# Kernel tuning notes

Measured on AMD Instinct MI355X. Metric: run time of the kernel, lower is better.

Reference implementation:

```python
import math
import jax
import jax.numpy as jnp
from jax import lax

D_MODEL = 2048
BATCH = 1
SEQ = 8192
DEPTH = 2

CTX_LEN = 256
N_EVEN = (DEPTH + 1) // 2
N_ODD = DEPTH // 2
RMS_EPS = 1e-6
N_MOD = 6

HY_WIDTH = D_MODEL // 2
HY_ORDER = 2
HY_CONV_W = 3
HY_EMB = 33
HY_BANDS = (HY_EMB - 1) // 2
HY_FFN = 64
HY_N_FILT = 2 * HY_ORDER * HY_WIDTH
HY_DECAY_TARGET = 1e-2
HY_FAST_PCT = 0.3
HY_SLOW_PCT = 1.5
GM_WIDTH = D_MODEL // 2
GM_CHUNK = 128
GM_HEADS = 8
GM_HEAD_DIM = GM_WIDTH // GM_HEADS
EVEN_PROJ = (HY_ORDER + 1) * HY_WIDTH + 2 * GM_WIDTH
LRU_WIDTH = D_MODEL // 2
LRU_HEADS = 8
LRU_HEAD_DIM = LRU_WIDTH // LRU_HEADS
LRU_CONV_W = 4
LRU_C = 8.0
POOL_WIDTH = D_MODEL // 2
POOL_WINDOWS = (2, 4, 8, 16)
POOL_GROUP = POOL_WIDTH // len(POOL_WINDOWS)
ODD_PROJ = 2 * LRU_WIDTH + POOL_WIDTH
PEER_HEADS = 8
PEER_NKEYS = 128
PEER_N = PEER_NKEYS * PEER_NKEYS
PEER_DKEY = 256
PEER_TOPK = 16
PEER_BLOCK = 128


def rmsnorm(x, g):
    x32 = x.astype(jnp.float32)
    y = x32 * lax.rsqrt(jnp.mean(x32 * x32, axis=-1, keepdims=True) + RMS_EPS)
    return y.astype(x.dtype) * g


def modulate(x, shift, scale):
    return x * (1 + scale) + shift


def dwconv_centred(x, w, b):
    width = w.shape[0]
    left = (width - 1) // 2
    L = x.shape[1]
    xp = jnp.pad(x, ((0, 0), (left, width - 1 - left), (0, 0)))
    y = b
    for k in range(width):
        y = y + w[k] * xp[:, k:k + L]
    return y


def hyena_filters(L, w1, b1, w2, b2, w3, freq, deltas):
    t = jnp.arange(L, dtype=jnp.float32)
    t_norm = t / max(L - 1, 1)
    bands = jnp.linspace(1e-4, HY_BANDS - 1, HY_BANDS, dtype=jnp.float32)
    ang = (2.0 * math.pi / L) * t[:, None] * bands[None, :]
    feats = jnp.concatenate([t_norm[:, None], jnp.cos(ang), -jnp.sin(ang)], axis=-1)
    h = jnp.sin(freq * (feats @ w1 + b1))
    h = jnp.sin(freq * (h @ w2 + b2))
    h = (h @ w3) * jnp.exp(-t_norm[:, None] * jnp.abs(deltas))
    h = h.astype(jnp.float32).reshape(L, 2, HY_ORDER, HY_WIDTH)
    return h / jnp.sum(jnp.abs(h), axis=(0, 1), keepdims=True)


def long_conv_bidir(u, h_fwd, h_bwd):
    L = u.shape[1]
    k = jnp.concatenate([h_fwd, h_bwd[::-1]], axis=0)
    U = jnp.fft.rfft(u.astype(jnp.float32), n=2 * L, axis=1)
    K = jnp.fft.rfft(k, n=2 * L, axis=0)
    y = jnp.fft.irfft(U * K[None], n=2 * L, axis=1)[:, :L]
    return y.astype(u.dtype)


def even_mixer(h, w_in, conv_w, conv_b, f_w1, f_b1, f_w2, f_b2, f_w3, f_freq, f_deltas, hy_bias,
               gm_norm, gm_ws, gm_bs, w_out):
    B, L, _ = h.shape
    proj = h @ w_in
    za = dwconv_centred(proj[..., :(HY_ORDER + 1) * HY_WIDTH], conv_w, conv_b)
    parts = jnp.split(za, HY_ORDER + 1, axis=-1)
    filt = hyena_filters(L, f_w1, f_b1, f_w2, f_b2, f_w3, f_freq, f_deltas)
    z = parts[0]
    for n in range(HY_ORDER):
        z = parts[n + 1] * (long_conv_bidir(z, filt[:, 0, n], filt[:, 1, n]) + hy_bias[n] * z)
    u, vg = jnp.split(jax.nn.gelu(proj[..., (HY_ORDER + 1) * HY_WIDTH:]), 2, axis=-1)
    vg = rmsnorm(vg, gm_norm).reshape(B, L // GM_CHUNK, GM_CHUNK, GM_HEADS, GM_HEAD_DIM)
    s = jnp.einsum('hpq,bnqhc->bnphc', gm_ws, vg) + gm_bs.T[:, :, None]
    yb = u * s.reshape(B, L, GM_WIDTH)
    return jnp.concatenate([z, yb], axis=-1) @ w_out


def linear_scan(a, b, h0, reverse):
    if reverse:
        b = b.at[:, -1].add(a[:, -1] * h0)
    else:
        b = b.at[:, 0].add(a[:, 0] * h0)

    def combine(e1, e2):
        a1, b1 = e1
        a2, b2 = e2
        return a1 * a2, a2 * b1 + b2

    _, hs = lax.associative_scan(combine, (a, b), reverse=reverse, axis=1)
    return hs


def rglru_direction(xr, w_a, b_a, w_x, b_x, lam, h0, reverse):
    B, L, _ = xr.shape
    x32 = xr.astype(jnp.float32)
    xh = x32.reshape(B, L, LRU_HEADS, LRU_HEAD_DIM)
    r = jax.nn.sigmoid(jnp.einsum('blhi,hij->blhj', xh, w_a).reshape(B, L, LRU_WIDTH) + b_a)
    i = jax.nn.sigmoid(jnp.einsum('blhi,hij->blhj', xh, w_x).reshape(B, L, LRU_WIDTH) + b_x)
    log_a = -LRU_C * r * jax.nn.softplus(-lam)
    a = jnp.exp(log_a)
    b = jnp.sqrt(-jnp.expm1(2.0 * log_a)) * (i * x32)
    return linear_scan(a, b, h0, reverse)


def multiscale_pool(xp, w, b, scale):
    B, L, _ = xp.shape
    t = jnp.arange(L)
    outs = []
    for g, win in enumerate(POOL_WINDOWS):
        xg = xp[..., g * POOL_GROUP:(g + 1) * POOL_GROUP].astype(jnp.float32)
        cs = jnp.concatenate([jnp.zeros((B, 1, POOL_GROUP), jnp.float32), jnp.cumsum(xg, axis=1)], axis=1)
        lo = jnp.clip(t - win // 2, 0, L)
        hi = jnp.clip(t + win // 2, 0, L)
        mean = (cs[:, hi] - cs[:, lo]) / (hi - lo).astype(jnp.float32)[None, :, None]
        outs.append((mean - xg).astype(xp.dtype) @ w[g] + b[g])
    return jnp.concatenate(outs, axis=-1) * scale


def odd_mixer(h, init_f, init_b, w_in, conv_w, conv_b, lru_wa, lru_ba, lru_wx, lru_bx, lru_lam,
              pool_w, pool_b, pool_scale, w_out, with_output):
    proj = h @ w_in
    xr = dwconv_centred(proj[..., LRU_WIDTH:2 * LRU_WIDTH], conv_w, conv_b)
    hf = rglru_direction(xr, lru_wa[0], lru_ba[0], lru_wx[0], lru_bx[0], lru_lam[0], init_f, False)
    hb = rglru_direction(xr, lru_wa[1], lru_ba[1], lru_wx[1], lru_bx[1], lru_lam[1], init_b, True)
    states = (hf[:, -1], hb[:, 0])
    if not with_output:
        return None, states
    yc = jax.nn.gelu(proj[..., :LRU_WIDTH]) * (hf + hb).astype(h.dtype)
    yd = multiscale_pool(proj[..., 2 * LRU_WIDTH:], pool_w, pool_b, pool_scale)
    return jnp.concatenate([yc, yd], axis=-1) @ w_out, states


def peer(h, q_w, sub_keys, u_tab, v_tab):
    B, L, D = h.shape
    T = B * L
    hf = h.reshape(T, D)
    q = (hf @ q_w).reshape(T, PEER_HEADS, 2, PEER_DKEY // 2).astype(jnp.float32)
    s = jnp.einsum('thsk,hsnk->thsn', q, sub_keys.astype(jnp.float32))
    s_top, i_top = lax.top_k(s, PEER_TOPK)
    cand = (s_top[:, :, 0, :, None] + s_top[:, :, 1, None, :]).reshape(T, PEER_HEADS, PEER_TOPK * PEER_TOPK)
    c_top, c_idx = lax.top_k(cand, PEER_TOPK)
    idx_a = jnp.take_along_axis(i_top[:, :, 0], c_idx // PEER_TOPK, axis=-1)
    idx_b = jnp.take_along_axis(i_top[:, :, 1], c_idx % PEER_TOPK, axis=-1)
    expert = idx_a * PEER_NKEYS + idx_b
    gate = jax.nn.softmax(c_top, axis=-1).astype(h.dtype)
    nb = T // PEER_BLOCK

    def block(args):
        xb, eb, gb = args
        act = jax.nn.gelu(jnp.einsum('td,thkd->thk', xb, u_tab[eb]))
        return jnp.einsum('thk,thkd->td', gb * act, v_tab[eb])

    out = lax.map(block, (hf.reshape(nb, PEER_BLOCK, D),
                          expert.reshape(nb, PEER_BLOCK, PEER_HEADS, PEER_TOPK),
                          gate.reshape(nb, PEER_BLOCK, PEER_HEADS, PEER_TOPK)))
    return out.reshape(B, L, D)


def setup_inputs(seed: int = 0) -> dict:
    key = jax.random.key(seed)
    ks = iter(jax.random.split(key, 64))
    D = D_MODEL

    def nrm(shape, scale):
        return scale * jax.random.normal(next(ks), shape, jnp.float32)

    min_decay = math.log(HY_DECAY_TARGET) / HY_SLOW_PCT
    max_decay = math.log(HY_DECAY_TARGET) / HY_FAST_PCT
    deltas = jnp.linspace(min_decay, max_decay, HY_N_FILT, dtype=jnp.float32)[None]
    hy_deltas = deltas * (1.0 + nrm((N_EVEN, HY_N_FILT), 0.05))
    a_pow = jax.random.uniform(next(ks), (N_ODD, 2, LRU_WIDTH), jnp.float32, 0.9, 0.999)
    s_lam = a_pow ** (1.0 / LRU_C)
    lru_lam = jnp.log(s_lam) - jnp.log1p(-s_lam)
    return {
        'x': nrm((BATCH, SEQ, D), 1.0),
        'c': nrm((BATCH, D), 1.0),
        'ctx': nrm((BATCH, CTX_LEN, D), 1.0),
        'c_ctx': nrm((D,), 1.0),
        'ada_w': nrm((DEPTH, D, N_MOD * D), 0.5 * D ** -0.5),
        'ada_b': nrm((DEPTH, N_MOD * D), 0.02),
        'norm_mix': 1.0 + nrm((DEPTH, D), 0.05),
        'norm_ffn': 1.0 + nrm((DEPTH, D), 0.05),
        'norm_final': 1.0 + nrm((D,), 0.05),
        'ev_w_in': nrm((N_EVEN, D, EVEN_PROJ), D ** -0.5),
        'ev_conv_w': nrm((N_EVEN, HY_CONV_W, (HY_ORDER + 1) * HY_WIDTH), HY_CONV_W ** -0.5),
        'ev_conv_b': nrm((N_EVEN, (HY_ORDER + 1) * HY_WIDTH), 0.02),
        'hy_w1': nrm((N_EVEN, HY_EMB, HY_FFN), HY_EMB ** -0.5),
        'hy_b1': nrm((N_EVEN, HY_FFN), 0.1),
        'hy_w2': nrm((N_EVEN, HY_FFN, HY_FFN), HY_FFN ** -0.5),
        'hy_b2': nrm((N_EVEN, HY_FFN), 0.1),
        'hy_w3': nrm((N_EVEN, HY_FFN, HY_N_FILT), HY_FFN ** -0.5),
        'hy_freq': 1.0 + nrm((N_EVEN, HY_FFN), 0.05),
        'hy_deltas': hy_deltas,
        'hy_bias': nrm((N_EVEN, HY_ORDER, HY_WIDTH), 0.5),
        'gm_norm': 1.0 + nrm((N_EVEN, GM_WIDTH), 0.05),
        'gm_ws': nrm((N_EVEN, GM_HEADS, GM_CHUNK, GM_CHUNK), GM_CHUNK ** -0.5),
        'gm_bs': 1.0 + nrm((N_EVEN, GM_HEADS, GM_CHUNK), 0.02),
        'ev_w_out': nrm((N_EVEN, D, D), D ** -0.5),
        'od_w_in': nrm((N_ODD, D, ODD_PROJ), D ** -0.5),
        'od_conv_w': nrm((N_ODD, LRU_CONV_W, LRU_WIDTH), LRU_CONV_W ** -0.5),
        'od_conv_b': nrm((N_ODD, LRU_WIDTH), 0.02),
        'lru_wa': nrm((N_ODD, 2, LRU_HEADS, LRU_HEAD_DIM, LRU_HEAD_DIM), LRU_HEAD_DIM ** -0.5),
        'lru_ba': nrm((N_ODD, 2, LRU_WIDTH), 0.02),
        'lru_wx': nrm((N_ODD, 2, LRU_HEADS, LRU_HEAD_DIM, LRU_HEAD_DIM), LRU_HEAD_DIM ** -0.5),
        'lru_bx': nrm((N_ODD, 2, LRU_WIDTH), 0.02),
        'lru_lam': lru_lam,
        'pool_w': nrm((N_ODD, len(POOL_WINDOWS), POOL_GROUP, POOL_GROUP), POOL_GROUP ** -0.5),
        'pool_b': nrm((N_ODD, len(POOL_WINDOWS), POOL_GROUP), 0.02),
        'pool_scale': 1.0 + nrm((N_ODD, POOL_WIDTH), 0.05),
        'od_w_out': nrm((N_ODD, D, D), D ** -0.5),
        'peer_q': nrm((DEPTH, D, PEER_HEADS * PEER_DKEY), D ** -0.5),
        'peer_keys': nrm((DEPTH, PEER_HEADS, 2, PEER_NKEYS, PEER_DKEY // 2), (PEER_DKEY // 2) ** -0.5),
        'peer_u': nrm((DEPTH, PEER_N, D), D ** -0.5),
        'peer_v': nrm((DEPTH, PEER_N, D), PEER_HEADS ** -0.5),
    }


# ... rest of the reference not shown
```

## Files before the change

### kernel.hip

```cpp
#include <hip/hip_runtime.h>
#include <hip/hip_cooperative_groups.h>
#include <stdint.h>
#include <cstdio>
namespace cg = cooperative_groups;

#ifndef ONE_LAUNCH
#define ONE_LAUNCH 1
#endif

typedef unsigned short bf16_t;
using bf16x8 = __attribute__((ext_vector_type(8))) short;
using f32x4 = __attribute__((ext_vector_type(4))) float;
using u32x4 = __attribute__((ext_vector_type(4))) unsigned int;
using u32x2 = __attribute__((ext_vector_type(2))) unsigned int;
__device__ __forceinline__ u32x4 mk4(unsigned a, unsigned b, unsigned c, unsigned d) { u32x4 r; r.x = a; r.y = b; r.z = c; r.w = d; return r; }
__device__ __forceinline__ u32x2 mk2(unsigned a, unsigned b) { u32x2 r; r.x = a; r.y = b; return r; }

#define TS 8448
#define TX 8192
#define DM 2048
#define NPH 19
#ifndef ONLY_PH
#define ONLY_PH -1
#endif
// ... 667 lines not shown
#pragma unroll
  for (int mi = 0; mi < 2; ++mi)
#pragma unroll
    for (int ni = 0; ni < 8; ++ni) {
      const int c = ni * 16 + (lane & 15);
      const int p0 = 32 * w + 16 * mi + (lane >> 4) * 4;
      const float4 u = *(const float4*)(p.PROJT + (size_t)(3072 + h * 128 + c) * TS + n * 128 + p0);
      const float uu[4] = {u.x, u.y, u.z, u.w};
#pragma unroll
      for (int j = 0; j < 4; ++j) {
        const int pp = p0 + j;
        const float s = acc[mi][ni][j] + p.gm_bs[h * 128 + pp];
        p.ABUF1[(size_t)(n * 128 + pp) * DM + 1024 + h * 128 + c] = f2bf(uu[j] * s);
      }
    }
  __syncthreads();
}

#define BF8(dst, o, q) dst[o + 0] = bflo(q.x); dst[o + 1] = bfhi(q.x); dst[o + 2] = bflo(q.y); dst[o + 3] = bfhi(q.y); \
                       dst[o + 4] = bflo(q.z); dst[o + 5] = bfhi(q.z); dst[o + 6] = bflo(q.w); dst[o + 7] = bfhi(q.w);
template <int LAST>
__device__ __forceinline__ void ph_peer(const P& p, int layer, int ntok, char* smem, int bid, int nb) {
  const int tid = tid_local();
  const int lane = tid & 63, w = tid >> 6;
  int* sExp = (int*)smem + w * 32;
  float* sGate = (float*)(smem + 512) + w * 32;
  uint32_t* LL = (uint32_t*)(smem + 1024) + w * 128;
  float* sPart = (float*)(smem + 4096);
  float* sRed = (float*)(smem + 4096 + 32768);
  const unsigned char* UBl = p.UB + (size_t)layer * 16384 * ROWB;
  const unsigned char* VBl = p.VB + (size_t)layer * 16384 * ROWB;
  const float* SUl = p.SU + layer * 16384;
  const float* SVl = p.SV + layer * 16384;
  const bf16_t* HP = LAST ? p.ABUF1 : p.ABUF0;
  int pi_ = 0, pj_ = 0;
  {
    int rem = lane;
    bool found = false;
#pragma unroll
    for (int ii = 0; ii < 16; ++ii) {
      const int nn = 16 / (ii + 1);
      if (!found && rem < nn) { pi_ = ii; pj_ = rem; found = true; }
      if (!found) rem -= nn;
    }
  }
  const bool pvalid_ = lane < 50;
  float scv[8];
  if (bid < ntok) {
    const float* sp = p.SC + (size_t)bid * DM + w * 512 + lane;
#pragma unroll
    for (int k = 0; k < 8; ++k) scv[k] = sp[k * 64];
  }
  for (int t = bid; t < ntok; t += nb) {
    for (int rep_ = 0; rep_ < REP_TOPK; ++rep_) {
      uint32_t key[4][2], prefix[4];
      int need[4];
#pragma unroll
      for (int g = 0; g < 4; ++g) {
        key[g][0] = (((fkey(scv[g * 2 + 0]) + 0x2000u) >> 14) << 7) | (uint32_t)lane;
        key[g][1] = (((fkey(scv[g * 2 + 1]) + 0x2000u) >> 14) << 7) | (uint32_t)(lane + 64);
        prefix[g] = 0u; need[g] = 16;
      }
#pragma unroll 4
      for (int bit = 24; bit >= 0; --bit) {
        const uint32_t mh = ~((1u << bit) - 1u);
#pragma unroll
        for (int g = 0; g < 4; ++g) {
          const uint32_t cand = prefix[g] | (1u << bit);
          const int c = __popcll(__ballot((key[g][0] & mh) == cand)) + __popcll(__ballot((key[g][1] & mh) == cand));
          const bool ge_ = c >= need[g];
          prefix[g] = ge_ ? cand : prefix[g];
          need[g] = ge_ ? need[g] : need[g] - c;
        }
      }
#pragma unroll
      for (int g = 0; g < 4; ++g) {
        const bool q0 = key[g][0] >= prefix[g], q1 = key[g][1] >= prefix[g];
        const unsigned long long b0 = __ballot(q0), b1 = __ballot(q1);
        const int r0 = __builtin_amdgcn_mbcnt_hi((unsigned)(b0 >> 32), __builtin_amdgcn_mbcnt_lo((unsigned)b0, 0u));
        const int r1 = __popcll(b0) + __builtin_amdgcn_mbcnt_hi((unsigned)(b1 >> 32), __builtin_amdgcn_mbcnt_lo((unsigned)b1, 0u));
        uint32_t* Ls = LL + (g >> 1) * 48 + (g & 1) * 16;
        if (q0) Ls[r0 & 15] = key[g][0];
        if (q1) Ls[r1 & 15] = key[g][1];
      }
      {
        uint32_t* Lg = LL + (lane >> 5) * 48 + ((lane >> 4) & 1) * 16;
        const uint32_t my = Lg[lane & 15];
        int rk = 0;
#pragma unroll
        for (int k = 0; k < 16; ++k) rk += (Lg[k] > my) ? 1 : 0;
        Lg[rk] = my;
      }
      uint32_t pk[2], cpre[2];
      int cneed[2];
#pragma unroll
      for (int hh = 0; hh < 2; ++hh) {
        const float s0 = funkey((LL[hh * 48 + pi_] >> 7) << 14);
        const float s1 = funkey((LL[hh * 48 + 16 + pj_] >> 7) << 14);
        pk[hh] = pvalid_ ? ((((fkey(s0 + s1) + 0x2000u) >> 14) << 8) | (uint32_t)(pi_ * 16 + pj_)) : 0u;
        cpre[hh] = 0u; cneed[hh] = 16;
      }
#pragma unroll 4
      for (int bit = 25; bit >= 0; --bit) {
        const uint32_t mh = ~((1u << bit) - 1u);
#pragma unroll
        for (int hh = 0; hh < 2; ++hh) {
          const uint32_t cand = cpre[hh] | (1u << bit);
          const int c = __popcll(__ballot((pk[hh] & mh) == cand));
          const bool ge_ = c >= cneed[hh];
          cpre[hh] = ge_ ? cand : cpre[hh];
          cneed[hh] = ge_ ? cneed[hh] : cneed[hh] - c;
        }
      }
#pragma unroll
      for (int hh = 0; hh < 2; ++hh) {
        uint32_t* L0 = LL + hh * 48;
        uint32_t* L1 = L0 + 16;
        uint32_t* L2 = L0 + 32;
        {
          const bool q = pk[hh] >= cpre[hh] && pk[hh] != 0u;
          const unsigned long long bq = __ballot(q);
          const int r = __builtin_amdgcn_mbcnt_hi((unsigned)(bq >> 32), __builtin_amdgcn_mbcnt_lo((unsigned)bq, 0u));
          if (q) L2[r & 15] = pk[hh];
        }
        const uint32_t mine = L2[lane & 15];
        const int cidx = (int)(mine & 255u);
        const float cv = funkey((mine >> 8) << 14);
        const int ia = (int)(L0[(cidx >> 4) & 15] & 127u);
        const int ib = (int)(L1[cidx & 15] & 127u);
        float mx = cv;
#pragma unroll
        for (int o = 8; o >= 1; o >>= 1) mx = fmaxf(mx, __shfl_xor(mx, o));
        const float ev = __expf(cv - mx);
        float sum = ev;
#pragma unroll
        for (int o = 8; o >= 1; o >>= 1) sum += __shfl_xor(sum, o);
        if (lane < 16) {
          sExp[hh * 16 + lane] = ia * 128 + ib;
          sGate[hh * 16 + lane] = ev / sum;
        }
      }
    }
    if (t + nb < ntok) {
      const float* sp = p.SC + (size_t)(t + nb) * DM + w * 512 + lane;
#pragma unroll
      for (int k = 0; k < 8; ++k) scv[k] = sp[k * 64];
    }
    u32x4 xq[4];
    {
      const u32x4* xr = (const u32x4*)(HP + (size_t)t * DM) + lane * 4;
#pragma unroll
      for (int q = 0; q < 4; ++q) xq[q] = xr[q];
    }
    float acc[32];
#pragma unroll
    for (int i = 0; i < 32; ++i) acc[i] = 0.f;
    u32x2 ub[2][3], vb[2][3];
    int ex[2], exn[2];
#pragma unroll
    for (int e = 0; e < 2; ++e) {
      exn[e] = __builtin_amdgcn_readfirstlane(sExp[e]);
      const u32x2* ur = (const u32x2*)(UBl + (size_t)exn[e] * ROWB) + lane;
#pragma unroll
      for (int jc = 0; jc < 3; ++jc) ub[e][jc] = ur[jc * 64];
    }
#pragma unroll 1
    for (int eb = 0; eb < 32; eb += 2) {
      float d[2];
#pragma unroll
      for (int e = 0; e < 2; ++e) {
        ex[e] = exn[e];
        v6u pk;
        pk[0] = ub[e][0].x; pk[1] = ub[e][0].y; pk[2] = ub[e][1].x; pk[3] = ub[e][1].y; pk[4] = ub[e][2].x; pk[5] = ub[e][2].y;
        const v32f uu = __builtin_amdgcn_cvt_scalef32_pk32_f32_fp6(pk, 1.0f);
        float sdot = 0.f;
#pragma unroll
        for (int q = 0; q < 4; ++q) {
          sdot += bflo(xq[q].x) * uu[q * 8 + 0] + bfhi(xq[q].x) * uu[q * 8 + 1] + bflo(xq[q].y) * uu[q * 8 + 2] + bfhi(xq[q].y) * uu[q * 8 + 3] +
                  bflo(xq[q].z) * uu[q * 8 + 4] + bfhi(xq[q].z) * uu[q * 8 + 5] + bflo(xq[q].w) * uu[q * 8 + 6] + bfhi(xq[q].w) * uu[q * 8 + 7];
        }
        d[e] = sdot;
        __builtin_amdgcn_sched_barrier(0);
      }
#pragma unroll
      for (int e = 0; e < 2; ++e) {
        const u32x2* vr = (const u32x2*)(VBl + (size_t)ex[e] * ROWB) + lane;
#pragma unroll
        for (int jc = 0; jc < 3; ++jc) vb[e][jc] = vr[jc * 64];
      }
      if (eb + 2 < 32) {
#pragma unroll
        for (int e = 0; e < 2; ++e) {
          exn[e] = __builtin_amdgcn_readfirstlane(sExp[eb + 2 + e]);
          const u32x2* ur = (const u32x2*)(UBl + (size_t)exn[e] * ROWB) + lane;
#pragma unroll
          for (int jc = 0; jc < 3; ++jc) ub[e][jc] = ur[jc * 64];
        }
      }
#pragma unroll
      for (int o = 32; o >= 1; o >>= 1) {
#pragma unroll
        for (int e = 0; e < 2; ++e) d[e] += __shfl_xor(d[e], o);
      }
#pragma unroll
      for (int e = 0; e < 2; ++e) {
        const float wg = sGate[eb + e] * gelu_f(d[e] * SUl[ex[e]]) * SVl[ex[e]];
        v6u pk;
        pk[0] = vb[e][0].x; pk[1] = vb[e][0].y; pk[2] = vb[e][1].x; pk[3] = vb[e][1].y; pk[4] = vb[e][2].x; pk[5] = vb[e][2].y;
        const v32f vv = __builtin_amdgcn_cvt_scalef32_pk32_f32_fp6(pk, 1.0f);
#pragma unroll
        for (int k = 0; k < 32; ++k) acc[k] += wg * vv[k];
        __builtin_amdgcn_sched_barrier(0);
      }
    }
    {
      float* dst = sPart + w * 2048 + lane * 32;
#pragma unroll
      for (int q = 0; q < 8; ++q) *(float4*)(dst + q * 4) = make_float4(acc[q * 4 + 0], acc[q * 4 + 1], acc[q * 4 + 2], acc[q * 4 + 3]);
    }
    __syncthreads();
    const int d0 = tid * 8;
    float r[8];
    {
      float4 a = *(const float4*)(sPart + d0), b = *(const float4*)(sPart + d0 + 4);
#pragma unroll
      for (int ww = 1; ww < 4; ++ww) {
        const float4 a2 = *(const float4*)(sPart + ww * 2048 + d0), b2 = *(const float4*)(sPart + ww * 2048 + d0 + 4);
        a.x += a2.x; a.y += a2.y; a.z += a2.z; a.w += a2.w; b.x += b2.x; b.y += b2.y; b.z += b2.z; b.w += b2.w;
      }
      r[0] = a.x; r[1] = a.y; r[2] = a.z; r[3] = a.w; r[4] = b.x; r[5] = b.y; r[6] = b.z; r[7] = b.w;
    }
    const int which = (t < TX) ? 0 : 1;
    const float* md = p.MOD + (size_t)(layer * 2 + which) * 12288;
    float* xrow = p.XA + (size_t)t * DM;
    float ss = 0.f;
#pragma unroll
    for (int hq = 0; hq < 2; ++hq) {
      const float4 xv = *(const float4*)(xrow + d0 + hq * 4);
      const float4 g2 = *(const float4*)(md + 5 * DM + d0 + hq * 4);
      float4 o;
      o.x = xv.x + g2.x * r[hq * 4 + 0]; o.y = xv.y + g2.y * r[hq * 4 + 1];
      o.z = xv.z + g2.z * r[hq * 4 + 2]; o.w = xv.w + g2.w * r[hq * 4 + 3];
      r[hq * 4 + 0] = o.x; r[hq * 4 + 1] = o.y; r[hq * 4 + 2] = o.z; r[hq * 4 + 3] = o.w;
      ss += o.x * o.x + o.y * o.y + o.z * o.z + o.w * o.w;
      if (!LAST) *(float4*)(xrow + d0 + hq * 4) = o;
    }
    ss = wave_sum(ss);
    if (lane == 0) sRed[w] = ss;
    __syncthreads();
    const float rstd = rsqrtf((sRed[0] + sRed[1] + sRed[2] + sRed[3]) * (1.f / DM) + 1e-6f);
    if (LAST) {
      float* orow = p.out + (size_t)t * DM;
#pragma unroll
      for (int hq = 0; hq < 2; ++hq) {
        const float4 g = *(const float4*)(p.norm_final + d0 + hq * 4);
        float4 o;
        o.x = r[hq * 4 + 0] * rstd * g.x; o.y = r[hq * 4 + 1] * rstd * g.y; o.z = r[hq * 4 + 2] * rstd * g.z; o.w = r[hq * 4 + 3] * rstd * g.w;
        *(float4*)(orow + d0 + hq * 4) = o;
      }
    } else {
      const float* md1 = p.MOD + (size_t)(2 + which) * 12288;
      const float* gn = p.norm_mix + DM;
      uint32_t o[4];
#pragma unroll
      for (int hq = 0; hq < 2; ++hq) {
        const float4 g = *(const float4*)(gn + d0 + hq * 4);
        const float4 sh = *(const float4*)(md1 + 0 * DM + d0 + hq * 4);
        const float4 sc = *(const float4*)(md1 + 1 * DM + d0 + hq * 4);
        const float y0 = r[hq * 4 + 0] * rstd * g.x * (1.f + sc.x) + sh.x;
        const float y1 = r[hq * 4 + 1] * rstd * g.y * (1.f + sc.y) + sh.y;
        const float y2 = r[hq * 4 + 2] * rstd * g.z * (1.f + sc.z) + sh.z;
        const float y3 = r[hq * 4 + 3] * rstd * g.w * (1.f + sc.w) + sh.w;
        o[hq * 2 + 0] = pack2(y0, y1); o[hq * 2 + 1] = pack2(y2, y3);
      }
      *(u32x4*)(p.ABUF1 + (size_t)t * DM + d0) = mk4(o[0], o[1], o[2], o[3]);
    }
    __syncthreads();
  }
}

__device__ __forceinline__ void ph_scores(const P& p, int ph, char* smem, int bid, int nb) {
  const int tid = tid_local(), lane = tid & 63, wid = tid >> 6, wr = wid >> 1, wc = wid & 1;
        const int layer = (ph == 7) ? 0 : 1;
        const int numM = (ph == 7) ? 66 : 64;
        bf16_t* sA = (bf16_t*)smem;
        bf16_t* sB = sA + 128 * LDS_S;
        for (int id = bid; id < numM * 16; id += nb) {
          const int mt = id % numM, hs = id / numM;
          f32x4 acc[4][4];
          gemm_core(acc, p.QB + (size_t)mt * 128 * DM + hs * 128, DM, p.KEYB + (size_t)(layer * 16 + hs) * 128 * 128, 128, 128, sA, sB);
#pragma unroll
          for (int mi = 0; mi < 4; ++mi)
#pragma unroll
            for (int ni = 0; ni < 4; ++ni)
#pragma unroll
              for (int j = 0; j < 4; ++j) {
                const int row = mt * 128 + wr * 64 + mi * 16 + (lane >> 4) * 4 + j;
                const int col = wc * 64 + ni * 16 + (lane & 15);
                p.SC[(size_t)row * DM + hs * 128 + col] = acc[mi][ni][j];
              }
        }
}

#define XB_TMO      128
#define XB_XCNT(j)  (256  + 64 * (j))
#define XB_XSUB(j)  (1280 + 64 * (j))
#define XB_XGEN(j)  (2304 + 64 * (j))
#define XB_TOP      3328
#define XB_TOPGEN   3392
#define XCD_BAR_WORDS 3456
#define XB_SPIN_CAP (1u << 22)
#define LAS __attribute__((address_space(3)))
__device__ __forceinline__ unsigned xb_ld(unsigned* p)              { return __hip_atomic_load(p, __ATOMIC_RELAXED, __HIP_MEMORY_SCOPE_AGENT); }
__device__ __forceinline__ unsigned xb_add(unsigned* p, unsigned v) { return __hip_atomic_fetch_add(p, v, __ATOMIC_RELAXED, __HIP_MEMORY_SCOPE_AGENT); }
__device__ __forceinline__ unsigned xb_xcc_id() { return (unsigned)__builtin_amdgcn_s_getreg((3 << 11) | 20) & 0xFu; }
#define XB_SPIN(cond, bar) do { unsigned _sp = 0; while (cond) { __builtin_amdgcn_s_sleep(1); \
    if ((++_sp & 255u) == 0u) { if (xb_ld(&(bar)[XB_TMO])) break; if (_sp > XB_SPIN_CAP) { atomicAdd(&(bar)[XB_TMO], 1u); break; } } } } while (0)
struct XcdBarrier { unsigned* bar; unsigned x; volatile LAS unsigned* st; };
__device__ __forceinline__ XcdBarrier xcd_barrier_post(unsigned* bar, volatile LAS unsigned* st) {
  XcdBarrier b; b.bar = bar; b.x = xb_xcc_id(); b.st = st;
  if (tid_local() == 0) (void)xb_add(&bar[XB_XCNT(b.x)], 1u);
  return b;
}
__device__ __forceinline__ void xcd_barrier_complete(unsigned* bar, unsigned x, unsigned& nloc, unsigned& nx, unsigned G) {
  unsigned sum, cnt, mine, sp = 0u;
  for (;;) {
    sum = 0u; cnt = 0u; mine = 0u;
#pragma unroll
    for (unsigned j = 0; j < 16; ++j) { const unsigned c = xb_ld(&bar[XB_XCNT(j)]); sum += c; cnt += (c > 0u) ? 1u : 0u; mine = (j == x) ? c : mine; }
    if (sum == G) break;
    __builtin_amdgcn_s_sleep(1);
    if ((++sp & 255u) == 0u) { if (xb_ld(&bar[XB_TMO])) break; if (sp > XB_SPIN_CAP) { atomicAdd(&bar[XB_TMO], 1u); break; } }
  }
  nloc = mine > 0u ? mine : 1u; nx = cnt > 0u ? cnt : 1u;
}
__device__ __forceinline__ void xcd_barrier_impl(unsigned* bar, unsigned x, volatile LAS unsigned* st, int tid_, unsigned G_) {
  asm volatile("s_waitcnt vmcnt(0)" ::: "memory");
  __syncthreads();
  if (tid_ == 0) {
    __builtin_amdgcn_s_waitcnt(0);
    const unsigned nloc = st[0], nx = st[1];
    const unsigned old = xb_add(&bar[XB_XSUB(x)], 1u);
    const unsigned gen = old / nloc;
    if (old + 1u == (gen + 1u) * nloc) {
      __builtin_amdgcn_fence(__ATOMIC_RELEASE, "agent");
      asm volatile("s_waitcnt vmcnt(0)" ::: "memory");
      const unsigned og = xb_add(&bar[XB_TOP], 1u);
      const unsigned tg = og / nx;
      if (og + 1u == (tg + 1u) * nx) xb_add(&bar[XB_TOPGEN], 1u);
      else XB_SPIN(xb_ld(&bar[XB_TOPGEN]) == tg, bar);
      __builtin_amdgcn_fence(__ATOMIC_ACQUIRE, "agent");
      xb_add(&bar[XB_XGEN(x)], 1u);
      asm volatile("s_waitcnt vmcnt(0)" ::: "memory");
    } else {
      XB_SPIN(xb_ld(&bar[XB_XGEN(x)]) == gen, bar);
      __builtin_amdgcn_fence(__ATOMIC_ACQUIRE, "agent");
      asm volatile("s_waitcnt vmcnt(0)" ::: "memory");
    }
  }
  __syncthreads();
}

template <bool COOP>
__global__ void __launch_bounds__(256, 2) mega(P p, int ph_lo, int ph_hi) {
  __shared__ __attribute__((aligned(16))) char smem[61424];
  const int bid = blockIdx.x, nb = gridDim.x;
  const int tid0 = tid_local();
#define PH_IDS int tid = tid_local(); const int lane = tid & 63, wid = tid >> 6, wr = wid >> 1, wc = wid & 1; (void)lane; (void)wr; (void)wc;
  if constexpr (COOP) { if (ph_hi < 0) cg::this_grid().sync(); }
  __shared__ uint4 xb_words;
  XcdBarrier xb;
  xb.bar = p.BAR; xb.x = 0u; xb.st = (volatile LAS unsigned*)&xb_words;
  if constexpr (COOP) {
    if (tid0 == 0) { xb.st[0] = 0u; xb.st[1] = 0u; }
    __syncthreads();
    xb = xcd_barrier_post(p.BAR, (volatile LAS unsigned*)&xb_words);
    if (tid0 == 0) {
      unsigned nloc = 1u, nx = 1u;
      xcd_barrier_complete(p.BAR, xb.x, nloc, nx, (unsigned)nb);
      xb.st[0] = nloc; xb.st[1] = nx;
    }
    __syncthreads();
  }
  {
    {
      if (PHON(0) && ph_lo <= 0 && 0 < ph_hi) { const int ph = 0; (void)ph;
        PH_IDS
        for (int rep_ = 0; rep_ < REP_P0; ++rep_) {
        ph_ada(p, smem, bid, nb, 0);
        ph_h2(p, smem, bid, nb);
        transpose_job(p.hy_w3, p.W3T, 64, 4096, 1, smem, bid, nb);
        transpose_job(p.ev_w_in, p.WT_EVIN, 2048, 5120, 1, smem, bid, nb);
        transpose_job(p.ev_w_out, p.WT_EVOUT, 2048, 2048, 1, smem, bid, nb);
        transpose_job(p.peer_q, p.WT_PQ, 2048, 2048, 1, smem, bid, nb);
        ph_small_convert(p, bid, nb);
        }
        if constexpr (COOP) if (ph + 1 < ph_hi) xcd_barrier_impl(xb.bar, xb.x, xb.st, (int)tid_local(), (unsigned)nb);
      }
      if (PHON(1) && ph_lo <= 1 && 1 < ph_hi) { const int ph = 1; (void)ph;
        PH_IDS
        for (int rep_ = 0; rep_ < REP_GEMM; ++rep_) {
        ph_norm(p.x, p.ctx, TS, p.norm_mix, p.MOD, p.MOD + 12288, 0, 1, p.ABUF0, bid, nb);
        gemm_phase(p.H2B, 64, p.W3T, 64, TS, 4096, 64, smem, bid, nb, [&](int row0, int col, f32x4 v) {
          const float ad = fabsf(p.hy_deltas[col]);
          float o[4];
#pragma unroll
          for (int j = 0; j < 4; ++j) {
            const int row = row0 + j;
            const float tn = row < TX ? (float)row * (1.f / 8191.f) : (float)(row - TX) * (1.f / 255.f);
            o[j] = v[j] * __expf(-tn * ad);
          }
          *(u32x2*)(p.FILT + (size_t)col * TS + row0) = mk2(pack2(o[0], o[1]), pack2(o[2], o[3]));
        });
        }
        if constexpr (COOP) if (ph + 1 < ph_hi) xcd_barrier_impl(xb.bar, xb.x, xb.st, (int)tid_local(), (unsigned)nb);
      }
      if (PHON(2) && ph_lo <= 2 && 2 < ph_hi) { const int ph = 2; (void)ph;
        PH_IDS
        for (int rep_ = 0; rep_ < REP_GEMM; ++rep_) {
        gemm_phase(p.ABUF0, DM, p.WT_EVIN, DM, TS, 5120, DM, smem, bid, nb, [&](int row0, int col, f32x4 v) {
          float4 o;
          if (col < 3072) { o.x = v[0]; o.y = v[1]; o.z = v[2]; o.w = v[3]; }
          else { o.x = gelu_f(v[0]); o.y = gelu_f(v[1]); o.z = gelu_f(v[2]); o.w = gelu_f(v[3]); }
          *(float4*)(p.PROJT + (size_t)col * TS + row0) = o;
        });
        }
        if constexpr (COOP) if (ph + 1 < ph_hi) xcd_barrier_impl(xb.bar, xb.x, xb.st, (int)tid_local(), (unsigned)nb);
      }
      if (PHON(3) && ph_lo <= 3 && 3 < ph_hi) { const int ph = 3; (void)ph;
        PH_IDS
        for (int rep_ = 0; rep_ < REP_P3; ++rep_) {
        const bool conv_first = ((bid / (nb >> 1)) & 1) != 0;
#define LATE_PREP() { ph_tables(p, bid, nb); __syncthreads(); ph_ada(p, smem, bid, nb, 1); \
          transpose_job(p.od_w_in, p.WT_ODIN, 2048, 3072, 1, smem, bid, nb); \
          transpose_job(p.od_w_out, p.WT_ODOUT, 2048, 2048, 1, smem, bid, nb); \
          transpose_job(p.peer_q + (size_t)DM * DM, p.WT_PQ + (size_t)DM * DM, 2048, 2048, 1, smem, bid, nb); \
          transpose_job(p.pool_w, p.WTPOOL, 256, 256, 4, smem, bid, nb); __syncthreads(); }
        if (conv_first) LATE_PREP()
        for (int item = bid; item < 2048 + 528; item += nb) {
          if (item < 1024) hyena_item<0>(p, smem, item);
          else if (item < 2048) hyena_item<1>(p, smem, item - 1024);
          else gmlp_item(p, smem, (item - 2048) >> 3, (item - 2048) & 7);
        }
        if (!conv_first) LATE_PREP()
        }
        if constexpr (COOP) if (ph + 1 < ph_hi) xcd_barrier_impl(xb.bar, xb.x, xb.st, (int)tid_local(), (unsigned)nb);
      }
      if (PHON(4) && ph_lo <= 4 && 4 < ph_hi) { const int ph = 4; (void)ph;
        PH_IDS
        for (int rep_ = 0; rep_ < REP_GEMM; ++rep_) {
        gemm_phase(p.ABUF1, DM, p.WT_EVOUT, DM, TS, DM, DM, smem, bid, nb, [&](int row0, int col, f32x4 v) {
#pragma unroll
          for (int j = 0; j < 4; ++j) {
            const int row = row0 + j;
            const float base = row < TX ? p.x[(size_t)row * DM + col] : p.ctx[(size_t)(row - TX) * DM + col];
            const float g = p.MOD[(size_t)(row < TX ? 0 : 1) * 12288 + 2 * DM + col];
            p.XA[(size_t)row * DM + col] = base + g * v[j];
          }
        });
        }
        if constexpr (COOP) if (ph + 1 < ph_hi) xcd_barrier_impl(xb.bar, xb.x, xb.st, (int)tid_local(), (unsigned)nb);
      }
      if (PHON(5) && ph_lo <= 5 && 5 < ph_hi) { const int ph = 5; (void)ph;
        PH_IDS
        ph_norm(p.XA, p.XA + (size_t)TX * DM, TS, p.norm_ffn, p.MOD, p.MOD + 12288, 3, 4, p.ABUF0, bid, nb);
        if constexpr (COOP) if (ph + 1 < ph_hi) xcd_barrier_impl(xb.bar, xb.x, xb.st, (int)tid_local(), (unsigned)nb);
      }
      if (PHON(6) && ph_lo <= 6 && 6 < ph_hi) { const int ph = 6; (void)ph;
        PH_IDS
        for (int rep_ = 0; rep_ < REP_GEMM; ++rep_) {
        gemm_phase(p.ABUF0, DM, p.WT_PQ, DM, TS, DM, DM, smem, bid, nb, [&](int row0, int col, f32x4 v) {
#pragma unroll
          for (int j = 0; j < 4; ++j) p.QB[(size_t)(row0 + j) * DM + col] = f2bf(v[j]);
        });
        }
        if constexpr (COOP) if (ph + 1 < ph_hi) xcd_barrier_impl(xb.bar, xb.x, xb.st, (int)tid_local(), (unsigned)nb);
      }
      if (PHON(7) && ph_lo <= 7 && 7 < ph_hi) { const int ph = 7; ph_scores(p, 7, smem, bid, nb);
        if constexpr (COOP) if (ph + 1 < ph_hi) xcd_barrier_impl(xb.bar, xb.x, xb.st, (int)tid_local(), (unsigned)nb);
      }
      if (PHON(8) && ph_lo <= 8 && 8 < ph_hi) { const int ph = 8; (void)ph;
        PH_IDS
        ph_peer<0>(p, 0, TS, smem, bid, nb);
        if constexpr (COOP) if (ph + 1 < ph_hi) xcd_barrier_impl(xb.bar, xb.x, xb.st, (int)tid_local(), (unsigned)nb);
      }
      if (PHON(9) && ph_lo <= 9 && 9 < ph_hi) { const int ph = 9; (void)ph;
        PH_IDS
        for (int rep_ = 0; rep_ < REP_GEMM; ++rep_) {
        gemm_phase(p.ABUF1, DM, p.WT_ODIN, DM, TS, 3072, DM, smem, bid, nb, [&](int row0, int col, f32x4 v) {
#pragma unroll
          for (int j = 0; j < 4; ++j) p.PROJ1[(size_t)(row0 + j) * 3072 + col] = (col < 1024) ? gelu_f(v[j]) : v[j];
        });
        }
        if constexpr (COOP) if (ph + 1 < ph_hi) xcd_barrier_impl(xb.bar, xb.x, xb.st, (int)tid_local(), (unsigned)nb);
      }
      if (PHON(10) && ph_lo <= 10 && 10 < ph_hi) { const int ph = 10; (void)ph;
        PH_IDS
        for (int rep_ = 0; rep_ < REP_L1S; ++rep_) {
        for (int idx = bid * 256 + tid; idx < TS * 256; idx += nb * 256) {
          const int t = idx >> 8, c4 = (idx & 255) * 4;
          const int lo = t < TX ? 0 : TX, hi = t < TX ? TX : TS;
          float4 a = *(const float4*)(p.od_conv_b + c4);
#pragma unroll
          for (int k = 0; k < 4; ++k) {
            const int tt = t + k - 1;
            if (tt >= lo && tt < hi) {
              const float4 xv = *(const float4*)(p.PROJ1 + (size_t)tt * 3072 + 1024 + c4);
              const float4 wv = *(const float4*)(p.od_conv_w + k * 1024 + c4);
              a.x += wv.x * xv.x; a.y += wv.y * xv.y; a.z += wv.z * xv.z; a.w += wv.w * xv.w;
            }
          }
          *(float4*)(p.XR + (size_t)t * 1024 + c4) = a;
          *(u32x2*)(p.XRB + (size_t)t * 1024 + c4) = mk2(pack2(a.x, a.y), pack2(a.z, a.w));
        }
        for (int idx = bid * 256 + tid; idx < TX * 256; idx += nb * 256) {
          const int t = idx >> 8, c4 = (idx & 255) * 4;
          const int half = 1 << (c4 >> 8);
          const int lo = (t - half) < 0 ? 0 : (t - half);
          const int hi = (t + half) > TX ? TX : (t + half);
          float4 s = make_float4(0.f, 0.f, 0.f, 0.f);
          for (int q = lo; q < hi; ++q) {
            const float4 xv = *(const float4*)(p.PROJ1 + (size_t)q * 3072 + 2048 + c4);
            s.x += xv.x; s.y += xv.y; s.z += xv.z; s.w += xv.w;
          }
          const float inv = 1.f / (float)(hi - lo);
          const float4 x0 = *(const float4*)(p.PROJ1 + (size_t)t * 3072 + 2048 + c4);
          *(u32x2*)(p.PD + (size_t)t * 1024 + c4) = mk2(pack2(s.x * inv - x0.x, s.y * inv - x0.y), pack2(s.z * inv - x0.z, s.w * inv - x0.w));
        }
        }
        if constexpr (COOP) if (ph + 1 < ph_hi) xcd_barrier_impl(xb.bar, xb.x, xb.st, (int)tid_local(), (unsigned)nb);
      }
      if (PHON(11) && ph_lo <= 11 && 11 < ph_hi) { const int ph = 11; (void)ph;
        PH_IDS
        for (int rep_ = 0; rep_ < REP_L1S; ++rep_) {
        bf16_t* sA = (bf16_t*)smem;
        bf16_t* sB = sA + 128 * LDS_S;
        for (int id = bid; id < 2112 + 512; id += nb) {
          f32x4 acc[4][4];
          if (id < 2112) {
            const int mt = id % 66, g = id / 66, dir = g >> 4, hh = g & 15, h = hh >> 1, half = hh & 1;
            gemm_core(acc, p.XRB + (size_t)mt * 128 * 1024 + h * 128, 1024, p.WG + (size_t)(dir * 16 + hh) * 128 * 128, 128, 128, sA, sB);
#pragma unroll
            for (int gq = 0; gq < 2; ++gq) {
              const int c = h * 128 + half * 64 + (wc * 2 + gq) * 16 + (lane & 15);
              const float ba = p.lru_ba[dir * 1024 + c], bx = p.lru_bx[dir * 1024 + c];
              const float sp = log1pf(expf(-p.lru_lam[dir * 1024 + c]));
#pragma unroll
              for (int mi = 0; mi < 4; ++mi)
#pragma unroll
                for (int j = 0; j < 4; ++j) {
                  const int t = mt * 128 + wr * 64 + mi * 16 + (lane >> 4) * 4 + j;
                  const float r = sigmoid_f(acc[mi][2 * gq][j] + ba);
                  const float ii = sigmoid_f(acc[mi][2 * gq + 1][j] + bx);
                  const float la = -8.f * r * sp;
                  const float a = expf(la);
                  const float b = sqrtf(-expm1f(2.f * la)) * ii * p.XR[(size_t)t * 1024 + c];
                  p.ABA[((size_t)dir * TS + t) * 1024 + c] = a;
                  p.ABB[((size_t)dir * TS + t) * 1024 + c] = b;
                }
            }
          } else {
            const int id2 = id - 2112, mt = id2 & 63, rest = id2 >> 6, g = rest >> 1, nh = rest & 1;
            gemm_core(acc, p.PD + (size_t)mt * 128 * 1024 + g * 256, 1024, p.WTPOOL + (size_t)g * 256 * 256 + (size_t)nh * 128 * 256, 256, 256, sA, sB);
#pragma unroll
            for (int mi = 0; mi < 4; ++mi)
#pragma unroll
              for (int ni = 0; ni < 4; ++ni) {
                const int cc = g * 256 + nh * 128 + wc * 64 + ni * 16 + (lane & 15);
                const float pb = p.pool_b[cc], ps = p.pool_scale[cc];
#pragma unroll
                for (int j = 0; j < 4; ++j) {
                  const int t = mt * 128 + wr * 64 + mi * 16 + (lane >> 4) * 4 + j;
                  p.ABUF0[(size_t)t * DM + 1024 + cc] = f2bf((acc[mi][ni][j] + pb) * ps);
                }
              }
          }
        }
        }
        if constexpr (COOP) if (ph + 1 < ph_hi) xcd_barrier_impl(xb.bar, xb.x, xb.st, (int)tid_local(), (unsigned)nb);
      }
      if (PHON(12) && ph_lo <= 12 && 12 < ph_hi) { const int ph = 12; (void)ph;
        PH_IDS
        for (int rep_ = 0; rep_ < REP_L1S; ++rep_) {
        for (int item = bid; item < 2 * 132 * 4; item += nb) {
          const int dir = item / 528, rem = item % 528, k = rem >> 2, c = (rem & 3) * 256 + tid;
          const float* pa = p.ABA + (size_t)dir * TS * 1024 + c;
          const float* pb = p.ABB + (size_t)dir * TS * 1024 + c;
          float Pp = 1.f, H = 0.f;
#pragma unroll 8
          for (int s = 0; s < 64; ++s) {
            const int t = dir ? (k * 64 + 63 - s) : (k * 64 + s);
            const float a = pa[(size_t)t * 1024], b = pb[(size_t)t * 1024];
            H = a * H + b; Pp *= a;
          }
          p.AGG[(size_t)(dir * 132 + k) * 1024 + c] = make_float2(Pp, H);
        }
        }
        if constexpr (COOP) if (ph + 1 < ph_hi) xcd_barrier_impl(xb.bar, xb.x, xb.st, (int)tid_local(), (unsigned)nb);
      }
      if (PHON(13) && ph_lo <= 13 && 13 < ph_hi) { const int ph = 13; (void)ph;
        PH_IDS
        for (int rep_ = 0; rep_ < REP_L1S; ++rep_) {
        float* hf = (float*)smem;
        for (int item = bid; item < 1024; item += nb) {
          const int k = item >> 3, cb = item & 7, cl = tid & 127, c = cb * 128 + cl, dir = tid >> 7;
          const float2* ag = p.AGG + (size_t)dir * 132 * 1024 + c;
          const int npre = 4 + (dir ? (127 - k) : k);
          float h = 0.f;
#pragma unroll 8
          for (int v = 0; v < npre; ++v) {
            const int q = dir ? (v < 4 ? 131 - v : 131 - v) : (v < 4 ? 128 + v : v - 4);
            const float2 g = ag[(size_t)q * 1024];
            h = g.x * h + g.y;
          }
          const float* pa = p.ABA + (size_t)dir * TS * 1024 + c;
          const float* pb = p.ABB + (size_t)dir * TS * 1024 + c;
          if (dir == 0) {
#pragma unroll 8
            for (int s = 0; s < 64; ++s) {
              const int t = k * 64 + s;
              h = pa[(size_t)t * 1024] * h + pb[(size_t)t * 1024];
              hf[s * 128 + cl] = h;
            }
          }
          __syncthreads();
          if (dir == 1) {
#pragma unroll 8
            for (int s = 63; s >= 0; --s) {
              const int t = k * 64 + s;
              h = pa[(size_t)t * 1024] * h + pb[(size_t)t * 1024];
              const float y = p.PROJ1[(size_t)t * 3072 + c] * (hf[s * 128 + cl] + h);
              p.ABUF0[(size_t)t * DM + c] = f2bf(y);
            }
          }
          __syncthreads();
        }
        }
        if constexpr (COOP) if (ph + 1 < ph_hi) xcd_barrier_impl(xb.bar, xb.x, xb.st, (int)tid_local(), (unsigned)nb);
      }
      if (PHON(14) && ph_lo <= 14 && 14 < ph_hi) { const int ph = 14; (void)ph;
        PH_IDS
        gemm_phase(p.ABUF0, DM, p.WT_ODOUT, DM, TX, DM, DM, smem, bid, nb, [&](int row0, int col, f32x4 v) {
          const float g = p.MOD[(size_t)2 * 12288 + 2 * DM + col];
#pragma unroll
          for (int j = 0; j < 4; ++j) {
            float* d = p.XA + (size_t)(row0 + j) * DM + col;
            *d = *d + g * v[j];
          }
        });
        if constexpr (COOP) if (ph + 1 < ph_hi) xcd_barrier_impl(xb.bar, xb.x, xb.st, (int)tid_local(), (unsigned)nb);
      }
      if (PHON(15) && ph_lo <= 15 && 15 < ph_hi) { const int ph = 15; (void)ph;
        PH_IDS
        ph_norm(p.XA, p.XA + (size_t)TX * DM, TX, p.norm_ffn + DM, p.MOD + 2 * 12288, p.MOD + 3 * 12288, 3, 4, p.ABUF1, bid, nb);
        if constexpr (COOP) if (ph + 1 < ph_hi) xcd_barrier_impl(xb.bar, xb.x, xb.st, (int)tid_local(), (unsigned)nb);
      }
      if (PHON(16) && ph_lo <= 16 && 16 < ph_hi) { const int ph = 16; (void)ph;
        PH_IDS
        for (int rep_ = 0; rep_ < REP_GEMM; ++rep_) {
        gemm_phase(p.ABUF1, DM, p.WT_PQ + (size_t)DM * DM, DM, TX, DM, DM, smem, bid, nb, [&](int row0, int col, f32x4 v) {
#pragma unroll
          for (int j = 0; j < 4; ++j) p.QB[(size_t)(row0 + j) * DM + col] = f2bf(v[j]);
        });
        }
        if constexpr (COOP) if (ph + 1 < ph_hi) xcd_barrier_impl(xb.bar, xb.x, xb.st, (int)tid_local(), (unsigned)nb);
      }
      if (PHON(7) && ph_lo <= 17 && 17 < ph_hi) { const int ph = 17; ph_scores(p, 17, smem, bid, nb);
        if constexpr (COOP) if (ph + 1 < ph_hi) xcd_barrier_impl(xb.bar, xb.x, xb.st, (int)tid_local(), (unsigned)nb);
      }
      if (PHON(18) && ph_lo <= 18 && 18 < ph_hi) { const int ph = 18; (void)ph;
        PH_IDS
        for (int rep_ = 0; rep_ < REP_P18; ++rep_) {
        ph_peer<1>(p, 1, TX, smem, bid, nb);
        }
        if constexpr (COOP) if (ph + 1 < ph_hi) xcd_barrier_impl(xb.bar, xb.x, xb.st, (int)tid_local(), (unsigned)nb);
      }
    }
  }
}

extern "C" void kernel_launch(void* const* d_in, const int* in_sizes, int n_in, void* d_out, int out_size, void* d_ws,
                              size_t ws_size, hipStream_t stream) {
  P p{};
  const float** pin = (const float**)&p;
  for (int i = 0; i < 40; ++i) pin[i] = (const float*)d_in[i];
  p.out = (float*)d_out;
  char* ws = (char*)d_ws;
  size_t off = 0;
  auto alloc = [&](size_t bytes) { char* r = ws + off; off += (bytes + 255) & ~(size_t)255; return r; };
  p.MOD = (float*)alloc(4 * 12288 * 4);
  p.H2B = (bf16_t*)alloc((size_t)TS * 64 * 2);
  p.W3T = (bf16_t*)alloc((size_t)4096 * 64 * 2);
  p.WT_EVIN = (bf16_t*)alloc((size_t)5120 * 2048 * 2);
  p.WT_EVOUT = (bf16_t*)alloc((size_t)2048 * 2048 * 2);
  p.WT_ODIN = (bf16_t*)alloc((size_t)3072 * 2048 * 2);
  p.WT_ODOUT = (bf16_t*)alloc((size_t)2048 * 2048 * 2);
  p.WT_PQ = (bf16_t*)alloc((size_t)2 * 2048 * 2048 * 2);
  p.WG = (bf16_t*)alloc((size_t)2 * 16 * 128 * 128 * 2);
  p.KEYB = (bf16_t*)alloc((size_t)2 * 16 * 128 * 128 * 2);
  p.GMWS = (bf16_t*)alloc((size_t)8 * 128 * 128 * 2);
  p.WTPOOL = (bf16_t*)alloc((size_t)4 * 256 * 256 * 2);
  p.UB = (unsigned char*)alloc((size_t)2 * 16384 * 2048);
  p.VB = (unsigned char*)alloc((size_t)2 * 16384 * 2048);
  p.SU = (float*)alloc((size_t)2 * 16384 * 4);
  p.SV = (float*)alloc((size_t)2 * 16384 * 4);
  p.ABUF0 = (bf16_t*)alloc((size_t)TS * DM * 2);
  p.ABUF1 = (bf16_t*)alloc((size_t)TS * DM * 2);
  {
    char* r1 = alloc((size_t)5120 * TS * 4);
    p.PROJT = (float*)r1;
    p.PROJ1 = (float*)r1;
    p.XR = (float*)(r1 + (size_t)TS * 3072 * 4);
    p.XRB = (bf16_t*)(r1 + (size_t)TS * 3072 * 4 + (size_t)TS * 1024 * 4);
    p.PD = (bf16_t*)(r1 + (size_t)TS * 3072 * 4 + (size_t)TS * 1024 * 4 + (size_t)TS * 1024 * 2);
  }
  {
    char* r2 = alloc((size_t)2 * 2 * TS * 1024 * 4);
    p.FILT = (bf16_t*)r2;
    p.Z1 = (float*)(r2 + (size_t)4096 * TS * 2);
    p.ABA = (float*)r2;
    p.ABB = (float*)(r2 + (size_t)2 * TS * 1024 * 4);
  }
  p.XA = (float*)alloc((size_t)TS * DM * 4);
  p.QB = (bf16_t*)alloc((size_t)TS * DM * 2);
  p.SC = (float*)alloc((size_t)TS * DM * 4);
  p.AGG = (float2*)alloc((size_t)2 * 132 * 1024 * 8);
  p.BAR = (unsigned*)alloc(XCD_BAR_WORDS * 4);
  if (off > ws_size) { fprintf(stderr, "workspace too small: need %zu have %zu\n", off, ws_size); return; }

#if ONE_LAUNCH
  static int grid_blocks = 0;
  if (!grid_blocks) {
    int dev = 0, cus = 0, per_cu = 0;
    hipGetDevice(&dev);
    hipDeviceGetAttribute(&cus, hipDeviceAttributeMultiprocessorCount, dev);
    hipOccupancyMaxActiveBlocksPerMultiprocessor(&per_cu, mega<true>, 256, 0);
    if (per_cu > 2) per_cu = 2;
    grid_blocks = cus * per_cu;
  }
  int lo = 0, hi = NPH;
  void* args[] = {&p, &lo, &hi};
  hipMemsetAsync(p.BAR, 0, XCD_BAR_WORDS * 4, stream);
  hipError_t e = hipLaunchCooperativeKernel((void*)mega<true>, dim3(grid_blocks), dim3(256), args, 0, stream);
  if (e != hipSuccess) fprintf(stderr, "cooperative launch failed: %s (grid %d)\n", hipGetErrorString(e), grid_blocks);
#else
  for (int ph = 0; ph < NPH; ++ph) mega<false><<<512, 256, 0, stream>>>(p, ph, ph + 1);
#endif
}
```

Baseline: 3.519 ms.

## Fuse PEER query projection with product-key score GEMM per tile

Merges the query projection GEMM and the key-score GEMM into one phase. Each 128x128 query tile is kept in LDS as bf16 and immediately multiplied against its 128 keys, so scores are written directly. This removes the QB round trip through global memory and one grid-wide barrier per layer. In exchange, key operands are read straight from global memory without LDS staging, and the phase list now has gaps at phases 7 and 17.

```diff
diff --git a/kernel.hip b/kernel.hip
--- a/kernel.hip
+++ b/kernel.hip
@@ -993,6 +993,60 @@
         }
 }
 
+__device__ __forceinline__ void ph_qscores(const P& p, int layer, int M, char* smem, int bid, int nb) {
+  const int tid = tid_local(), lane = tid & 63, wid = tid >> 6, wr = wid >> 1, wc = wid & 1;
+  bf16_t* sA = (bf16_t*)smem;
+  bf16_t* sB = sA + 128 * LDS_S;
+  bf16_t* sQ = (bf16_t*)smem;
+  const bf16_t* A = layer ? p.ABUF1 : p.ABUF0;
+  const bf16_t* W = p.WT_PQ + (size_t)layer * DM * DM;
+  const int numM = M >> 7, numN = 16, total = numM * numN;
+  const int vb = ((nb & 7) == 0) ? (bid & 7) * (nb >> 3) + (bid >> 3) : bid;
+  for (int id = vb; id < total; id += nb) {
+    const int gsz = 8 * numN, g = id / gsz, fm = g * 8;
+    const int rows = (numM - fm) < 8 ? (numM - fm) : 8;
+    const int r = id - g * gsz;
+    const int mt = fm + r % rows, nt = r / rows;
+    f32x4 acc[4][4];
+    gemm_core_t<4>(acc, A + (size_t)mt * 128 * DM, DM, W + (size_t)nt * 128 * DM, DM, DM, sA, sB);
+    __syncthreads();
+#pragma unroll
+    for (int mi = 0; mi < 4; ++mi)
+#pragma unroll
+      for (int ni = 0; ni < 4; ++ni)
+#pragma unroll
+        for (int j = 0; j < 4; ++j)
+          sQ[(wr * 64 + mi * 16 + (lane >> 4) * 4 + j) * 136 + wc * 64 + ni * 16 + (lane & 15)] = f2bf(acc[mi][ni][j]);
+    __syncthreads();
+    const bf16_t* Kb = p.KEYB + (size_t)(layer * 16 + nt) * 128 * 128;
+    f32x4 acc2[4][4];
+#pragma unroll
+    for (int mi = 0; mi < 4; ++mi)
+#pragma unroll
+      for (int ni = 0; ni < 4; ++ni) acc2[mi][ni] = (f32x4){0.f, 0.f, 0.f, 0.f};
+#pragma unroll
+    for (int ks = 0; ks < 4; ++ks) {
+      bf16x8 af[4], bk[4];
+#pragma unroll
+      for (int mi = 0; mi < 4; ++mi) af[mi] = *(const bf16x8*)(sQ + (wr * 64 + mi * 16 + (lane & 15)) * 136 + ks * 32 + (lane >> 4) * 8);
+#pragma unroll
+      for (int ni = 0; ni < 4; ++ni) bk[ni] = *(const bf16x8*)(Kb + (wc * 64 + ni * 16 + (lane & 15)) * 128 + ks * 32 + (lane >> 4) * 8);
+#pragma unroll
+      for (int mi = 0; mi < 4; ++mi)
+#pragma unroll
+        for (int ni = 0; ni < 4; ++ni)
+          acc2[mi][ni] = __builtin_amdgcn_mfma_f32_16x16x32_bf16(af[mi], bk[ni], acc2[mi][ni], 0, 0, 0);
+    }
+#pragma unroll
+    for (int mi = 0; mi < 4; ++mi)
+#pragma unroll
+      for (int ni = 0; ni < 4; ++ni)
+#pragma unroll
+        for (int j = 0; j < 4; ++j)
+          p.SC[(size_t)(mt * 128 + wr * 64 + mi * 16 + (lane >> 4) * 4 + j) * DM + nt * 128 + wc * 64 + ni * 16 + (lane & 15)] = acc2[mi][ni][j];
+  }
+}
+
 #define XB_TMO      128
 #define XB_XCNT(j)  (256  + 64 * (j))
 #define XB_XSUB(j)  (1280 + 64 * (j))
@@ -1158,16 +1212,7 @@
         if constexpr (COOP) if (ph + 1 < ph_hi) xcd_barrier_impl(xb.bar, xb.x, xb.st, (int)tid_local(), (unsigned)nb);
       }
       if (PHON(6) && ph_lo <= 6 && 6 < ph_hi) { const int ph = 6; (void)ph;
-        PH_IDS
-        for (int rep_ = 0; rep_ < REP_GEMM; ++rep_) {
-        gemm_phase(p.ABUF0, DM, p.WT_PQ, DM, TS, DM, DM, smem, bid, nb, [&](int row0, int col, f32x4 v) {
-#pragma unroll
-          for (int j = 0; j < 4; ++j) p.QB[(size_t)(row0 + j) * DM + col] = f2bf(v[j]);
-        });
-        }
-        if constexpr (COOP) if (ph + 1 < ph_hi) xcd_barrier_impl(xb.bar, xb.x, xb.st, (int)tid_local(), (unsigned)nb);
-      }
-      if (PHON(7) && ph_lo <= 7 && 7 < ph_hi) { const int ph = 7; ph_scores(p, 7, smem, bid, nb);
+        ph_qscores(p, 0, TS, smem, bid, nb);
         if constexpr (COOP) if (ph + 1 < ph_hi) xcd_barrier_impl(xb.bar, xb.x, xb.st, (int)tid_local(), (unsigned)nb);
       }
       if (PHON(8) && ph_lo <= 8 && 8 < ph_hi) { const int ph = 8; (void)ph;
@@ -1347,16 +1392,7 @@
         if constexpr (COOP) if (ph + 1 < ph_hi) xcd_barrier_impl(xb.bar, xb.x, xb.st, (int)tid_local(), (unsigned)nb);
       }
       if (PHON(16) && ph_lo <= 16 && 16 < ph_hi) { const int ph = 16; (void)ph;
-        PH_IDS
-        for (int rep_ = 0; rep_ < REP_GEMM; ++rep_) {
-        gemm_phase(p.ABUF1, DM, p.WT_PQ + (size_t)DM * DM, DM, TX, DM, DM, smem, bid, nb, [&](int row0, int col, f32x4 v) {
-#pragma unroll
-          for (int j = 0; j < 4; ++j) p.QB[(size_t)(row0 + j) * DM + col] = f2bf(v[j]);
-        });
-        }
-        if constexpr (COOP) if (ph + 1 < ph_hi) xcd_barrier_impl(xb.bar, xb.x, xb.st, (int)tid_local(), (unsigned)nb);
-      }
-      if (PHON(7) && ph_lo <= 17 && 17 < ph_hi) { const int ph = 17; ph_scores(p, 17, smem, bid, nb);
+        ph_qscores(p, 1, TX, smem, bid, nb);
         if constexpr (COOP) if (ph + 1 < ph_hi) xcd_barrier_impl(xb.bar, xb.x, xb.st, (int)tid_local(), (unsigned)nb);
       }
       if (PHON(18) && ph_lo <= 18 && 18 < ph_hi) { const int ph = 18; (void)ph;
```

New measurement: 3.498 ms. No clear change (-0.6%).
